# Optimization experiments

Measured on AMD Instinct MI355X. Metric: run time of the kernel, lower is better.

Reference implementation:

```python
"""One inference step of a 2-layer hybrid streaming encoder trunk (parallel gated branches).

Each layer is one sub-layer with sandwich RMSNorm and adaLN conditioning:
  shift, scale, gate = silu(c) @ W_ada + b_ada
  h   = RMSNorm_pre(x) * (1 + scale) + shift
  z   = h @ W_in   (single combined projection; columns partitioned among all branches)
  A: multi-scale trailing mean pooling minus token (4 groups, windows 2/4/8/16), per-group linear, per-channel scale
  B: spatial gating unit on 128-position chunks, u * (tril(W_s) LN(v) + b), 4 channel groups
  C: gated linear attention (GLA) with low-rank data-dependent decay, per-token causal, blocked form
  every branch output * silu(its own gate path) -> branch projection to D_MODEL
  m   = sum_i sigmoid(gm_i) * branch_i ;  out = m @ W_out
  x   = x + gate * RMSNorm_post(out)

Inputs:
  x_prompt (BATCH, SEQ, D_MODEL), x_sample (DEC_BATCH, DEC_SEQ, D_MODEL)
  state_pool (DEPTH, DEC_BATCH, POOL_HIST, D_A)      last 15 pooling-branch input rows
  state_gla  (DEPTH, DEC_BATCH, GLA_HEADS, GLA_DK, GLA_DV)  GLA recurrent state
  c_prompt (BATCH, D_MODEL), c_sample (DEC_BATCH, D_MODEL)
  weights stacked with a leading DEPTH axis.
Outputs (tuple):
  y_prompt          (BATCH, SEQ, D_MODEL)
  y_sample          (DEC_BATCH, DEC_SEQ, D_MODEL)
  new_pool_prompt   (DEPTH, BATCH, POOL_HIST, D_A)
  new_gla_prompt    (DEPTH, BATCH, GLA_HEADS, GLA_DK, GLA_DV)
  new_pool_sample   (DEPTH, DEC_BATCH, POOL_HIST, D_A)
  new_gla_sample    (DEPTH, DEC_BATCH, GLA_HEADS, GLA_DK, GLA_DV)
  new_sgu_v_sample  (DEPTH, DEC_BATCH, DEC_SEQ, D_B)   normalised v rows of the open 128-chunk
"""
import jax, jax.numpy as jnp
from jax import lax
import numpy as np

D_MODEL = 1024
BATCH = 8
SEQ = 2048
DEPTH = 2
DEC_BATCH = 8
DEC_SEQ = 64
PAST_LEN = 2048

CHUNK = 64
EPS = 1e-6
N_BRANCH = 3
POOL_WINDOWS = (2, 4, 8, 16)
POOL_GROUPS = 4
POOL_GW = D_MODEL // 8
D_A = POOL_GROUPS * POOL_GW
POOL_HIST = 16 - 1
SGU_LEN = 128
SGU_GROUPS = 4
D_B = D_MODEL // 2
SGU_GW = D_B // SGU_GROUPS
GLA_HEADS = 4
GLA_DK = D_MODEL // 2 // GLA_HEADS
GLA_DV = D_MODEL // GLA_HEADS
D_CK = GLA_HEADS * GLA_DK
D_CV = GLA_HEADS * GLA_DV
GLA_RANK = 16
GLA_NORMALIZER = 16.0
GLA_BLOCK = CHUNK // 4
SPLIT_SIZES = (D_A, D_A, D_B, D_B, D_B, D_CK, D_CK, D_CV, D_CV, GLA_RANK, N_BRANCH * D_MODEL)
D_IN = 2 * D_A + 3 * D_B + 2 * D_CK + 2 * D_CV + GLA_RANK + N_BRANCH * D_MODEL


def rmsnorm(x, g):
    xf = x.astype(jnp.float32)
    y = xf * lax.rsqrt(jnp.mean(xf * xf, axis=-1, keepdims=True) + EPS)
    return (y * g.astype(jnp.float32)).astype(x.dtype)


def layernorm(x, g):
    xf = x.astype(jnp.float32)
    mu = jnp.mean(xf, axis=-1, keepdims=True)
    xc = xf - mu
    y = xc * lax.rsqrt(jnp.mean(xc * xc, axis=-1, keepdims=True) + EPS)
    return (y * g.astype(jnp.float32)).astype(x.dtype)


def split_cols(z):
    idx = [int(i) for i in np.cumsum(SPLIT_SIZES)[:-1]]
    return jnp.split(z, idx, axis=-1)


def ada_modulation(c, w, b):
    mod = (jax.nn.silu(c) @ w + b)[:, None, :]
    shift, scale, gate = jnp.split(mod, 3, axis=-1)
    return shift, scale, gate


def pool_mixer(a, hist, pos0, pool_w, pool_scale):
    """a (B,T,D_A), hist (B,POOL_HIST,D_A) rows before a. Trailing means via cumulative sums."""
    B, T, _ = a.shape
    full = jnp.concatenate([hist, a], axis=1)
    ff = full.astype(jnp.float32)
    cs = jnp.concatenate([jnp.zeros((B, 1, D_A), jnp.float32), jnp.cumsum(ff, axis=1)], axis=1)
    end = cs[:, POOL_HIST + 1:]
    pos = pos0 + jnp.arange(T)
    means = []
    for gi, w in enumerate(POOL_WINDOWS):
        sl = slice(gi * POOL_GW, (gi + 1) * POOL_GW)
        start = cs[:, POOL_HIST + 1 - w: POOL_HIST + 1 - w + T, sl]
        cnt = jnp.minimum(w, pos + 1).astype(jnp.float32)[None, :, None]
        means.append((end[..., sl] - start) / cnt)
    d = (jnp.concatenate(means, axis=-1) - ff[:, POOL_HIST:]).astype(a.dtype)
    d = d.reshape(B, T, POOL_GROUPS, POOL_GW)
    y = jnp.einsum('btgc,gcd->btgd', d, pool_w).reshape(B, T, D_A) * pool_scale
    new_hist = full[:, -POOL_HIST:]
    return y, new_hist


def sgu_mixer(u, v, norm_g, w_s, b_s):
    """u, v (B,T,D_B); T frames start a 128-aligned chunk (T multiple of 128 or T <= 128)."""
    B, T, _ = v.shape
    L = min(T, SGU_LEN)
    nc = T // L
    vn = layernorm(v, norm_g)
    vr = vn.reshape(B, nc, L, SGU_GROUPS, SGU_GW)
    wm = jnp.tril(w_s[:, :L, :L])
    bias = b_s[:, :L].T[None, None, :, :, None]
    s = jnp.einsum('gij,bnjgc->bnigc', wm, vr) + bias
    return u * s.reshape(B, T, D_B), vn


def gla_scan(q, k, v, log_a, s0):
    """Per-token GLA: S_t = diag(a_t) S_{t-1} + k_t^T v_t, o_t = q_t S_t, swept in GLA_BLOCK blocks.
    q,k,log_a (B,T,H,DK), v (B,T,H,DV), s0 (B,H,DK,DV)."""
    B, T = q.shape[0], q.shape[1]
    pad = (-T) % GLA_BLOCK
    padt = lambda t: jnp.pad(t.astype(jnp.float32), ((0, 0), (0, pad), (0, 0), (0, 0)))

    def to_blocks(t):
        Tp, H, X = t.shape[1], t.shape[2], t.shape[3]
        return t.reshape(B, Tp // GLA_BLOCK, GLA_BLOCK, H, X).transpose(1, 0, 3, 2, 4)

    qb, kb, vb, gb = (to_blocks(padt(t)) for t in (q, k, v, log_a))
    mask = jnp.tril(jnp.ones((GLA_BLOCK, GLA_BLOCK), bool))[:, :, None]

    def step(S, inp):
        qi, ki, vi, gi = inp
        bc = jnp.cumsum(gi, axis=2)
        diff = bc[:, :, :, None, :] - bc[:, :, None, :, :]
        decay = jnp.where(mask, jnp.exp(jnp.where(mask, diff, 0.0)), 0.0)
        att = jnp.einsum('bhid,bhjd,bhijd->bhij', qi, ki, decay)
        o = jnp.einsum('bhij,bhjv->bhiv', att, vi) + jnp.einsum('bhid,bhdv->bhiv', qi * jnp.exp(bc), S)
        blast = bc[:, :, -1]
        kdec = ki * jnp.exp(blast[:, :, None, :] - bc)
        S = jnp.exp(blast)[..., None] * S + jnp.einsum('bhjd,bhjv->bhdv', kdec, vi)
        return S, o

    s_fin, ob = lax.scan(step, s0.astype(jnp.float32), (qb, kb, vb, gb))
    o = ob.transpose(1, 0, 3, 2, 4).reshape(B, T + pad, GLA_HEADS, GLA_DV)[:, :T]
    return o.astype(v.dtype), s_fin.astype(s0.dtype)


def mixer_layer(x, c, pool_hist, gla_state, pos0, lp):
    (ada_w, ada_b, pre_g, post_g, w_in, pool_w, pool_scale, sgu_g, sgu_w, sgu_b,
     wa2, ba, gla_g, w_oa, w_ob, w_oc, w_out) = lp
    B, T, _ = x.shape
    shift, scale, gate = ada_modulation(c, ada_w, ada_b)
    h = rmsnorm(x, pre_g) * (1.0 + scale) + shift
    z = h @ w_in
    a, g_a, u, v_b, g_b, q, k, v_c, g_c, z_lr, g_m = split_cols(z)
    y_a, new_hist = pool_mixer(a, pool_hist, pos0, pool_w, pool_scale)
    y_a = y_a * jax.nn.silu(g_a)
    y_b, v_rows = sgu_mixer(u, v_b, sgu_g, sgu_w, sgu_b)
    y_b = y_b * jax.nn.silu(g_b)
    log_a = jax.nn.log_sigmoid((z_lr @ wa2 + ba).astype(jnp.float32)) / GLA_NORMALIZER
    heads = lambda t, d: t.reshape(B, T, GLA_HEADS, d)
    o, new_state = gla_scan(heads(q, GLA_DK) * (GLA_DK ** -0.5), heads(k, GLA_DK),
                            heads(v_c, GLA_DV), heads(log_a, GLA_DK), gla_state)
    y_c = rmsnorm(o, gla_g).reshape(B, T, D_CV) * jax.nn.silu(g_c)
    gm = jax.nn.sigmoid(g_m)
    m = (gm[..., :D_MODEL] * (y_a @ w_oa)
         + gm[..., D_MODEL:2 * D_MODEL] * (y_b @ w_ob)
         + gm[..., 2 * D_MODEL:] * (y_c @ w_oc))
    out = m @ w_out
    x = x + gate * rmsnorm(out, post_g)
    return x, new_hist, new_state, v_rows


def setup_inputs(seed: int = 0) -> dict:
    key = jax.random.key(seed)
    ks = jax.random.split(key, 26)
    nrm = lambda k, shape, s: jax.random.normal(k, shape, jnp.float32) * s
    D = D_MODEL
    return {
        "x_prompt": nrm(ks[0], (BATCH, SEQ, D), 1.0),
        "x_sample": nrm(ks[1], (DEC_BATCH, DEC_SEQ, D), 1.0),
        "state_pool": nrm(ks[2], (DEPTH, DEC_BATCH, POOL_HIST, D_A), 1.0),
        "state_gla": nrm(ks[3], (DEPTH, DEC_BATCH, GLA_HEADS, GLA_DK, GLA_DV), 1.0),
        "c_prompt": nrm(ks[4], (BATCH, D), 1.0),
        "c_sample": nrm(ks[5], (DEC_BATCH, D), 1.0),
        "ada_w": nrm(ks[6], (DEPTH, D, 3 * D), 0.3 * D ** -0.5),
        "ada_b": nrm(ks[7], (DEPTH, 3 * D), 0.1),
        "pre_norm_g": 1.0 + nrm(ks[8], (DEPTH, D), 0.05),
        "post_norm_g": 1.0 + nrm(ks[9], (DEPTH, D), 0.05),
        "w_in": nrm(ks[10], (DEPTH, D, D_IN), D ** -0.5),
        "pool_w": nrm(ks[11], (DEPTH, POOL_GROUPS, POOL_GW, POOL_GW), POOL_GW ** -0.5),
        "pool_scale": 1.0 + nrm(ks[12], (DEPTH, D_A), 0.1),
        "sgu_norm_g": 1.0 + nrm(ks[13], (DEPTH, D_B), 0.05),
        "sgu_w": nrm(ks[14], (DEPTH, SGU_GROUPS, SGU_LEN, SGU_LEN), SGU_LEN ** -0.5),
        "sgu_b": 1.0 + nrm(ks[15], (DEPTH, SGU_GROUPS, SGU_LEN), 0.1),
        "gla_wa2": nrm(ks[16], (DEPTH, GLA_RANK, D_CK), GLA_RANK ** -0.5),
        "gla_ba": nrm(ks[17], (DEPTH, D_CK), 0.1),
        "gla_norm_g": 1.0 + nrm(ks[18], (DEPTH, GLA_DV), 0.05),
        "w_oa": nrm(ks[19], (DEPTH, D_A, D), D_A ** -0.5),
        "w_ob": nrm(ks[20], (DEPTH, D_B, D), D_B ** -0.5),
        "w_oc": nrm(ks[21], (DEPTH, D_CV, D), D_CV ** -0.5),
        "w_out": nrm(ks[22], (DEPTH, D, D), D ** -0.5),
    }


def reference(x_prompt, x_sample, state_pool, state_gla, c_prompt, c_sample,
              ada_w, ada_b, pre_norm_g, post_norm_g, w_in, pool_w, pool_scale,
              sgu_norm_g, sgu_w, sgu_b, gla_wa2, gla_ba, gla_norm_g,
              w_oa, w_ob, w_oc, w_out):
    params = (ada_w, ada_b, pre_norm_g, post_norm_g, w_in, pool_w, pool_scale,
              sgu_norm_g, sgu_w, sgu_b, gla_wa2, gla_ba, gla_norm_g,
              w_oa, w_ob, w_oc, w_out)
    xp, xs = x_prompt, x_sample
    bp = xp.shape[0]
    pool_p, gla_p, pool_s, gla_s, sgu_s = [], [], [], [], []
    for l in range(DEPTH):
        lp = tuple(p[l] for p in params)
        hist0 = jnp.zeros((bp, POOL_HIST, D_A), xp.dtype)
        s0 = jnp.zeros((bp, GLA_HEADS, GLA_DK, GLA_DV), state_gla.dtype)
        xp, hp, sp, _ = mixer_layer(xp, c_prompt, hist0, s0, 0, lp)
        xs, hs, ss, vs = mixer_layer(xs, c_sample, state_pool[l], state_gla[l], PAST_LEN, lp)
        pool_p.append(hp)
        gla_p.append(sp)
        pool_s.append(hs)
        gla_s.append(ss)
        sgu_s.append(vs)
    new_pool_prompt = jnp.stack(pool_p)
    new_gla_prompt = jnp.stack(gla_p)
    new_pool_sample = jnp.stack(pool_s)
    new_gla_sample = jnp.stack(gla_s)
    new_sgu_v_sample = jnp.stack(sgu_s)
    return (xp, xs, new_pool_prompt, new_gla_prompt, new_pool_sample, new_gla_sample, new_sgu_v_sample)
```

## Files before the change

### kernel.hip

```cpp
#include <hip/hip_runtime.h>
#include <cstdio>
#include <cstdint>

#ifndef MK_N_LAUNCHES
#define MK_N_LAUNCHES 1
#endif

namespace pg8 {
#define PG8_LAS __attribute__((address_space(3)))
typedef unsigned short bf16_t;
typedef short bf16x8 __attribute__((ext_vector_type(8)));
typedef float f32x4 __attribute__((ext_vector_type(4)));
typedef unsigned u32x4 __attribute__((ext_vector_type(4)));
constexpr int BM = 256, BK = 64, HALF = 128, HTB = HALF * BK * 2, STAGE_BYTES = 8 * HTB, NXCD = 8, WGM = 8;

__host__ __device__ __forceinline__ int lds_byte(int r, int c) { const int st = (r >> 4) * 2 + (c >> 5), rr = r & 15, cc = c & 31, ob = rr * 64 + cc * 2; return st * 1024 + (ob ^ (((ob >> 9) & 1) << 5)); }
__host__ __device__ __forceinline__ void stage_rc(int b, int& R, int& C) { const int st = b / 1024, sb = b % 1024, swz = sb ^ (((sb >> 9) & 1) << 5); R = (st >> 1) * 16 + swz / 64; C = (st & 1) * 32 + (swz % 64) / 2; }
__host__ __device__ __forceinline__ int perm32(int rho) { const int n = rho >> 4, i = rho & 15; return 8 * (i >> 2) + 4 * n + (i & 3); }

struct Unit { int pm, pn; };
struct Gemm { const bf16_t* A; const bf16_t* Bt; int lda, ldb, K; };

struct StaticOrder {
    int nM, nN, nwg, G, c;
    __host__ __device__ void init(int nM_, int nN_, int G_, int c_) { nM = nM_; nN = nN_; nwg = nM * nN; G = G_; c = c_; }
    __host__ __device__ bool next(int i, Unit& u) const {
        const long L = (long)i * G + c; if (L >= nwg) return false;
        int wgid = (int)L; { const int q = nwg / NXCD, r = nwg % NXCD, xcd = wgid % NXCD, off = wgid / NXCD; wgid = (xcd < r ? xcd * (q + 1) : r * (q + 1) + (xcd - r) * q) + off; }
        const int nig = WGM * nN, gid = wgid / nig, fm = gid * WGM, gsz = (nM - fm) < WGM ? (nM - fm) : WGM;
        u.pm = fm + ((wgid % nig) % gsz); u.pn = (wgid % nig) / gsz; return true;
    }
};

typedef float f32x2_t __attribute__((ext_vector_type(2))); typedef __bf16 bf16x2_t __attribute__((ext_vector_type(2)));
__device__ __forceinline__ unsigned cvt_pk_bf16(float lo, float hi) { f32x2_t v = {lo, hi}; bf16x2_t b = __builtin_convertvector(v, bf16x2_t); return __builtin_bit_cast(unsigned, b); }
__device__ __forceinline__ float bflo(unsigned w) { return __uint_as_float(w << 16); }
__device__ __forceinline__ float bfhi(unsigned w) { return __uint_as_float(w & 0xffff0000u); }
__device__ __forceinline__ float sigmoidf_(float x) { return __builtin_amdgcn_rcpf(1.0f + __builtin_amdgcn_exp2f(-1.4426950408889634f * x)); }

struct EpiZ {
    static constexpr bool PERM = true, AFTER_DRAIN = false, KHOOK = false;
    bf16_t* Z; int ldz; float* pool_p; float* pool_s;
    __device__ __forceinline__ void operator()(const f32x4 (&acc)[2][2][4][2], const Unit& u, int wr, int wc, int fr, int fq) const {
        const int row0 = u.pm * BM + wr * 64 + fr, col0 = u.pn * BM + wc * 32 + 8 * fq;
#pragma unroll
        for (int ai = 0; ai < 2; ++ai)
#pragma unroll
            for (int m = 0; m < 4; ++m) {
                const int r = row0 + ai * HALF + m * 16; bf16_t* rowp = Z + (size_t)r * ldz + col0;
                float* prow = nullptr;
                if (u.pn < 2) {
                    if (r < 16384) { const int t = r & 2047; if (t >= 2033) prow = pool_p + (size_t)((r >> 11) * 15 + (t - 2033)) * 512; }
                    else { const int rs = r - 16384, t = rs & 63; if (t >= 49) prow = pool_s + (size_t)((rs >> 6) * 15 + (t - 49)) * 512; }
                }
#pragma unroll
                for (int bj = 0; bj < 2; ++bj) {
                    const f32x4 v0 = acc[ai][bj][m][0], v1 = acc[ai][bj][m][1];
                    u32x4 w; w.x = cvt_pk_bf16(v0[0], v0[1]); w.y = cvt_pk_bf16(v0[2], v0[3]); w.z = cvt_pk_bf16(v1[0], v1[1]); w.w = cvt_pk_bf16(v1[2], v1[3]);
                    *(u32x4*)(rowp + bj * HALF) = w;
                    if (prow) { *(f32x4*)(prow + col0 + bj * HALF) = v0; *(f32x4*)(prow + col0 + bj * HALF + 4) = v1; }
                }
            }
    }
};
struct EpiGm {
    static constexpr bool PERM = true, AFTER_DRAIN = false, KHOOK = false;
    bf16_t* Z; int ldz;
    __device__ __forceinline__ void operator()(const f32x4 (&acc)[2][2][4][2], const Unit& u, int wr, int wc, int fr, int fq) const {
        const int row0 = u.pm * BM + wr * 64 + fr, col0 = u.pn * BM + wc * 32 + 8 * fq;
#pragma unroll
        for (int ai = 0; ai < 2; ++ai)
#pragma unroll
            for (int m = 0; m < 4; ++m) {
                bf16_t* rowp = Z + (size_t)(row0 + ai * HALF + m * 16) * ldz + col0;
#pragma unroll
                for (int bj = 0; bj < 2; ++bj) {
                    const f32x4 v0 = acc[ai][bj][m][0], v1 = acc[ai][bj][m][1];
// ... 152 lines not shown
#undef PG8_MMA
#undef PG8_WAIT_V
#undef PG8_WAIT_L
#undef PG8_BAR
#undef PG8_SCHED
}
}

constexpr int NWAVES = 8;
constexpr int DM = 1024, MP = 16384, MS = 512, MT = MP + MS;
constexpr int SEQ = 2048, DSEQ = 64, DEPTH = 2, NB = 8;
constexpr int D_IN = 8720;
constexpr int ZP = 5632;
constexpr int CA = 0, CU = 512, CVB = 1024, CQ = 1536, CK = 2048, CGC = 2560, CGA = 3584, CGB = 4096, CVC = 4608, CY = 3584;
constexpr int N1A = 5632, N1B = 3072, N1 = N1A + N1B;
constexpr float EPS = 1e-6f;
constexpr size_t O_YP = 0, O_YS = 16777216, O_PP = 17301504, O_GP = 17424384, O_PS = 19521536, O_GS = 19644416, O_SV = 21741568, O_END = 22265856;

constexpr size_t MiB = 1u << 20;
constexpr size_t WS_CTL = 0, CTL_ZERO_BYTES = 64 * 1024;
constexpr size_t WS_MOD = 1 * MiB;
constexpr size_t WS_SGUW = 1 * MiB + 512 * 1024;
constexpr size_t WS_PWT = 1 * MiB + 768 * 1024;
constexpr size_t WS_ZLR = 2 * MiB;
constexpr size_t WS_WLR = 3 * MiB + 512 * 1024;
constexpr size_t WS_WLRB = 3 * MiB + 640 * 1024;
constexpr size_t WS_W1 = 4 * MiB;
constexpr size_t WS_WCAT = 38 * MiB;
constexpr size_t WS_WOUT = 46 * MiB;
constexpr size_t WS_XN = 50 * MiB;
constexpr size_t WS_Z = 83 * MiB;
constexpr size_t WS_ABUF = WS_Z + (size_t)MT * ZP * 2;
constexpr size_t WS_DEC = WS_ABUF + (size_t)1056 * 5120;
constexpr size_t WS_END = WS_DEC + (size_t)1056 * 512;
static_assert(WS_ZLR + (size_t)MT * 16 * 4 <= WS_WLR && WS_W1 + (size_t)2 * N1 * 1024 * 2 <= WS_WCAT && WS_WCAT + (size_t)2 * 1024 * 2048 * 2 <= WS_WOUT && WS_WOUT + (size_t)2 * 1024 * 1024 * 2 <= WS_XN && WS_XN + (size_t)MT * 1024 * 2 <= WS_Z, "ws map");
constexpr int CW_TMO = 0, CW_BAR = 4096;

constexpr int RING_BYTES = 131072, LDSCTL_OFF = RING_BYTES, MISC_OFF = LDSCTL_OFF + 320, LDS_BYTES = 147456;

#define GAS __attribute__((address_space(1)))
#define LAS __attribute__((address_space(3)))
typedef unsigned short bf16;
typedef unsigned v4u __attribute__((ext_vector_type(4)));
typedef unsigned v2u __attribute__((ext_vector_type(2)));
typedef float f32x4 __attribute__((ext_vector_type(4)));
typedef GAS unsigned gu32;
#define RLX_AGENT __ATOMIC_RELAXED, __HIP_MEMORY_SCOPE_AGENT
#define LDS_WAIT() asm volatile("s_waitcnt lgkmcnt(0)" ::: "memory")
__device__ __forceinline__ unsigned f2bf(float f) { unsigned u = __builtin_bit_cast(unsigned, f); return (u + 0x7fffu + ((u >> 16) & 1u)) >> 16; }
__device__ __forceinline__ unsigned pk2(float lo, float hi) { return f2bf(lo) | (f2bf(hi) << 16); }
__device__ __forceinline__ float bf2f(bf16 v) { return __uint_as_float((unsigned)v << 16); }
__device__ __forceinline__ float siluf_(float x) { return x * __builtin_amdgcn_rcpf(1.0f + __expf(-x)); }

#define XB_TMO      128
#define XB_XCNT(j)  (256  + 64 * (j))
#define XB_XSUB(j)  (1280 + 64 * (j))
#define XB_XGEN(j)  (2304 + 64 * (j))
#define XB_TOP      3328
#define XB_TOPGEN   3392
#define XCD_BAR_WORDS 3456
#define XB_SPIN_CAP (1u << 18)
__device__ __forceinline__ unsigned xb_ld(unsigned* p)              { return __hip_atomic_load(p, __ATOMIC_RELAXED, __HIP_MEMORY_SCOPE_AGENT); }
__device__ __forceinline__ unsigned xb_add(unsigned* p, unsigned v) { return __hip_atomic_fetch_add(p, v, __ATOMIC_RELAXED, __HIP_MEMORY_SCOPE_AGENT); }
__device__ __forceinline__ unsigned xb_xcc_id() { return (unsigned)__builtin_amdgcn_s_getreg((3 << 11) | 20) & 0xFu; }
#define XB_SPIN(cond, bar) do { unsigned _sp = 0; while (cond) { __builtin_amdgcn_s_sleep(1); \
    if ((++_sp & 255u) == 0u) { if (xb_ld(&(bar)[XB_TMO])) break; if (_sp > XB_SPIN_CAP) { atomicAdd(&(bar)[XB_TMO], 1u); break; } } } } while (0)
struct XcdBarrier { unsigned* bar; unsigned x; volatile LAS unsigned* st; };
__device__ __forceinline__ XcdBarrier xcd_barrier_post(unsigned* bar, volatile LAS unsigned* st) {
    XcdBarrier b; b.bar = bar; b.x = xb_xcc_id(); b.st = st;
// ... 79 lines not shown
    if (n < 1024) return 1024 + (n - 512);
    if (n < 1536) return 1536 + (n - 1024);
    if (n < 2048) return 2560 + (n - 1536);
    if (n < 2560) return 3072 + (n - 2048);
    if (n < 3584) return 4608 + (n - 2560);
    if (n < 4096) return 512 + (n - 3584);
    if (n < 4608) return 2048 + (n - 4096);
    if (n < 5632) return 3584 + (n - 4608);
    return 5648 + (n - 5632);
}
__device__ __forceinline__ int batch_of_row(int m) { return m < MP ? (m >> 11) : 8 + ((m - MP) >> 6); }

__device__ __forceinline__ void xn_rows2(const float* xrow0, const float* g, const float* mod  , bf16* orow0, int lane) {
    f32x4 v[2][4]; float s[2];
#pragma unroll
    for (int r = 0; r < 2; ++r)
#pragma unroll
        for (int j = 0; j < 4; ++j) v[r][j] = ((const GAS f32x4*)(xrow0 + (size_t)r * DM) + lane)[64 * j];
#pragma unroll
    for (int r = 0; r < 2; ++r) { float a = 0.f;
#pragma unroll
        for (int j = 0; j < 4; ++j) a += (v[r][j].x * v[r][j].x + v[r][j].y * v[r][j].y) + (v[r][j].z * v[r][j].z + v[r][j].w * v[r][j].w);
        s[r] = a; }
    s[0] = wave_sum(s[0]); s[1] = wave_sum(s[1]);
#pragma unroll
    for (int j = 0; j < 4; ++j) {
        const int c = 4 * lane + 256 * j;
        const f32x4 gg = *(const f32x4*)(g + c), sh = *(const f32x4*)(mod + c), sc = *(const f32x4*)(mod + 1024 + c);
#pragma unroll
        for (int r = 0; r < 2; ++r) {
            const float rstd = 1.0f / sqrtf(s[r] * (1.f / DM) + EPS);
            const f32x4 h = (v[r][j] * rstd) * gg * (sc + 1.0f) + sh;
            ((GAS unsigned long long*)(orow0 + (size_t)r * DM) + lane)[64 * j] = (unsigned long long)pk2(h.x, h.y) | ((unsigned long long)pk2(h.z, h.w) << 32);
        }
    }
}

constexpr int NPH = 18;

__global__ void __launch_bounds__(NWAVES * 64, 2) mk_fwd(Args args) {
    extern __shared__ __attribute__((aligned(16))) unsigned char lds[];
    Frame F;
    F.lds = (LAS unsigned char*)lds;
    volatile LAS unsigned* MISC = (volatile LAS unsigned*)(F.lds + MISC_OFF);
    F.tid = threadIdx.x; F.lane = F.tid & 63; F.wave = __builtin_amdgcn_readfirstlane(F.tid >> 6);
    F.G = gridDim.x; { const int bx = blockIdx.x; F.vcu = (F.G % 8 == 0) ? (bx % 8) * (F.G / 8) + bx / 8 : bx; }
    typedef const Args __attribute__((address_space(4)))* KArgs;
    KArgs ka = (KArgs)__builtin_amdgcn_kernarg_segment_ptr();
    unsigned char* ws = args.ws;
    gu32* ctl = (gu32*)(ws + WS_CTL);
    for (int u = F.tid; u < (LDS_BYTES - LDSCTL_OFF) / 4; u += NWAVES * 64) ((LAS unsigned*)(F.lds + LDSCTL_OFF))[u] = 0u;
    __syncthreads();
    XcdBarrier bar; bar.bar = (unsigned*)(ctl + CW_BAR); bar.x = 0; bar.st = nullptr;
    if (MK_N_LAUNCHES == 1) bar = xcd_barrier_post((unsigned*)(ctl + CW_BAR), MISC + 8);
#define GRID_BAR() do { if (MK_N_LAUNCHES == 1) { xcd_barrier(bar); if (REPS(15) == 2) xcd_barrier(bar); } } while (0)
    const int lo = args.ph_lo, hi = args.ph_hi;
#ifndef ABLMASK
#define ABLMASK 0xffff
#endif
#define IN(k) (lo <= (k) && (k) < hi)
#define PHASE_BEGIN() do { F.tid = opq((int)threadIdx.x); F.lane = F.tid & 63; unsigned long long kp_ = (unsigned long long)__builtin_amdgcn_kernarg_segment_ptr(); asm volatile("" : "+s"(kp_)); \
        ka = (KArgs)kp_; ws = ka->ws; dout = ka->out; } while (0)
#define KON(b) ((ABLMASK >> (b)) & 1)
#ifndef DUPMASK
#define DUPMASK 0
#endif
// ... 62 lines not shown
        }
        GRID_BAR();
    }
    if (KON(1) && IN(1)) for (int rep_ = 0; rep_ < REPS(1); ++rep_) {
        PHASE_BEGIN();
        for (int m = 2 * gw; m < MT; m += 2 * NGW) {
            const float* xrow = m < MP ? ka->in[I_XP] + (size_t)m * DM : ka->in[I_XS] + (size_t)(m - MP) * DM;
            xn_rows2(xrow, ka->in[I_PREG], mod_all + (size_t)batch_of_row(m) * 3072, XN + (size_t)m * DM, F.lane);
        }
        GRID_BAR();
    }
    for (int l = 0; l < DEPTH; ++l) {
        const int pb = 2 + 8 * l;
        const float* mod_l = mod_all + (size_t)l * 16 * 3072;
        const bf16* W1 = (const bf16*)(ws + WS_W1) + (size_t)l * N1 * 1024;
        if (KON(2) && IN(pb + 0)) {
        PHASE_BEGIN();
            {
                const bf16* wl = (const bf16*)(ws + WS_WLRB) + (size_t)l * 16 * 1024;
                const int fr = F.lane & 15, fq = F.lane >> 4;
                for (int tile = gw; tile < MT / 16; tile += NGW) {
                    const bf16* ap = XN + (size_t)(16 * tile + fr) * DM + 8 * fq; const bf16* bp = wl + (size_t)fr * 1024 + 8 * fq;
                    pg8::f32x4 acc = {0.f, 0.f, 0.f, 0.f};
#pragma unroll 8
                    for (int s = 0; s < 32; ++s) {
                        const pg8::bf16x8 af = *(const GAS pg8::bf16x8*)(ap + 32 * s), bf = *(const GAS pg8::bf16x8*)(bp + 32 * s);
                        acc = __builtin_amdgcn_mfma_f32_16x16x32_bf16(af, bf, acc, 0, 0, 0);
                    }
#pragma unroll
                    for (int e = 0; e < 4; ++e) zlr[(size_t)(16 * tile + 4 * fq + e) * 16 + fr] = acc[e];
                }
            }
            __syncthreads();
            pg8::Gemm g{XN, W1, 1024, 1024, 1024}; pg8::StaticOrder S; S.init(MT / 256, N1A / 256, F.G, (int)blockIdx.x);
            pg8::EpiZ E{Z, ZP, dout + O_PP + (size_t)l * NB * 15 * 512, dout + O_PS + (size_t)l * NB * 15 * 512};
            for (int rep_ = 0; rep_ < REPS(2); ++rep_) pg8::gemm_phase<pg8::EpiZ, pg8::StaticOrder, true>(F.lds, g, S, E);
            GRID_BAR();
        }
        if (KON(3) && IN(pb + 1)) {
        PHASE_BEGIN();
            {
                LAS float* at = (LAS float*)F.lds;
                LAS unsigned char* DT = F.lds + 79 * 128 * 4;
                const int fr = F.lane & 15, fq = F.lane >> 4;
                for (int it = F.vcu; it < (MT / 64) * 4; it += F.G) {
                    const int tile = it >> 2, g = it & 3, w = 2 << g;
                    const int m0 = tile * 64; const bool smp = m0 >= MP;
                    const int bb = smp ? ((m0 - MP) >> 6) : (m0 >> 11), t0 = smp ? 0 : (m0 & 2047), pos0 = smp ? SEQ : 0;
                    for (int i = F.tid; i < 79 * 16; i += 512) {
                        const int ri = i >> 4, p = i & 15, t = t0 - 15 + ri; f32x4 v0 = {0.f, 0.f, 0.f, 0.f}, v1 = v0;
                        if (t >= 0) { const v4u raw = *(const GAS v4u*)(Z + (size_t)(m0 - 15 + ri) * ZP + CA + g * 128 + 8 * p);
                            v0 = (f32x4){pg8::bflo(raw.x), pg8::bfhi(raw.x), pg8::bflo(raw.y), pg8::bfhi(raw.y)}; v1 = (f32x4){pg8::bflo(raw.z), pg8::bfhi(raw.z), pg8::bflo(raw.w), pg8::bfhi(raw.w)}; }
                        else if (smp) { const float* sp = ka->in[I_SPOOL] + (((size_t)l * NB + bb) * 15 + (15 + t)) * 512 + g * 128 + 8 * p; v0 = *(const f32x4*)sp; v1 = *(const f32x4*)(sp + 4); }
                        *(LAS f32x4*)(at + ri * 128 + 8 * p) = v0; *(LAS f32x4*)(at + ri * 128 + 8 * p + 4) = v1;
                    }
                    __syncthreads();
                    {
                        const int tt = F.tid >> 3, c0 = 16 * (F.tid & 7);
                        const int pos = pos0 + t0 + tt; const float rc = 1.0f / (float)((pos + 1) < w ? (pos + 1) : w);
                        f32x4 s[4];
#pragma unroll
                        for (int q = 0; q < 4; ++q) s[q] = (f32x4){0.f, 0.f, 0.f, 0.f};
                        for (int k = 0; k < w; ++k) {
#pragma unroll
                            for (int q = 0; q < 4; ++q) s[q] += *(const LAS f32x4*)(at + (tt + 15 - k) * 128 + c0 + 4 * q);
                        }
                        unsigned pk[8];
#pragma unroll
                        for (int q = 0; q < 4; ++q) { const f32x4 a0 = *(const LAS f32x4*)(at + (tt + 15) * 128 + c0 + 4 * q); const f32x4 dd = s[q] * rc - a0; pk[2 * q] = pk2(dd.x, dd.y); pk[2 * q + 1] = pk2(dd.z, dd.w); }
// ... 258 lines not shown
                    __syncthreads();
                }
#pragma unroll
                for (int k2 = 0; k2 < 2; ++k2)
#pragma unroll
                    for (int i = 0; i < 4; ++i) sout[(size_t)(16 * (2 * rto + k2) + 4 * fq + i) * 256] = accS[k2][i];
#undef SC_LOAD
#undef SC_STORE
#undef SC_PUBLISH
            }
            GRID_BAR();
        }
        if (KON(4) && IN(pb + 3)) {
        PHASE_BEGIN();
            for (int m = 2 * gw; m < MT; m += 2 * NGW) {
                v2u raw[8], graw[8]; float ss[8];
#pragma unroll
                for (int q = 0; q < 8; ++q) { const size_t rb = (size_t)(m + (q >> 2)) * ZP + (q & 3) * 256 + 4 * F.lane; raw[q] = *(const GAS v2u*)(Z + rb + CVC); graw[q] = *(const GAS v2u*)(Z + rb + CGC); }
                const f32x4 gg = *(const f32x4*)(ka->in[I_GLAG] + l * 256 + 4 * F.lane);
#pragma unroll
                for (int q = 0; q < 8; ++q) { const float o0 = pg8::bflo(raw[q].x), o1 = pg8::bfhi(raw[q].x), o2 = pg8::bflo(raw[q].y), o3 = pg8::bfhi(raw[q].y); ss[q] = wave_sum((o0 * o0 + o1 * o1) + (o2 * o2 + o3 * o3)); }
#pragma unroll
                for (int q = 0; q < 8; ++q) {
                    const float rstd = 1.0f / sqrtf(ss[q] * (1.f / 256.f) + EPS);
                    v2u w; w.x = pk2(pg8::bflo(raw[q].x) * rstd * gg.x * siluf_(pg8::bflo(graw[q].x)), pg8::bfhi(raw[q].x) * rstd * gg.y * siluf_(pg8::bfhi(graw[q].x)));
                    w.y = pk2(pg8::bflo(raw[q].y) * rstd * gg.z * siluf_(pg8::bflo(graw[q].y)), pg8::bfhi(raw[q].y) * rstd * gg.w * siluf_(pg8::bfhi(graw[q].y)));
                    *(GAS v2u*)(Z + (size_t)(m + (q >> 2)) * ZP + CVC + (q & 3) * 256 + 4 * F.lane) = w;
                }
            }
            GRID_BAR();
        }
        if (KON(5) && IN(pb + 4)) {
        PHASE_BEGIN();
            pg8::Gemm g{XN, W1 + (size_t)N1A * 1024, 1024, 1024, 1024}; pg8::StaticOrder S; S.init(MT / 256, N1B / 256, F.G, (int)blockIdx.x);
            pg8::EpiGm E{Z, ZP};
            for (int rep_ = 0; rep_ < REPS(5); ++rep_) pg8::gemm_phase<pg8::EpiGm, pg8::StaticOrder, true>(F.lds, g, S, E);
            GRID_BAR();
        }
        if (KON(6) && IN(pb + 5)) {
        PHASE_BEGIN();
            pg8::Gemm g{Z + CY, (const bf16*)(ws + WS_WCAT) + (size_t)l * 1024 * 2048, ZP, 2048, 2048}; pg8::StaticOrder S; S.init(MT / 256, 4, F.G, (int)blockIdx.x);
            pg8::EpiMerge E{Z, ZP, XN, 1024};
            for (int rep_ = 0; rep_ < REPS(6); ++rep_) pg8::gemm_phase<pg8::EpiMerge, pg8::StaticOrder, true>(F.lds, g, S, E);
            GRID_BAR();
        }
        if (KON(7) && IN(pb + 6)) {
        PHASE_BEGIN();
            pg8::Gemm g{XN, (const bf16*)(ws + WS_WOUT) + (size_t)l * 1024 * 1024, 1024, 1024, 1024}; pg8::StaticOrder S; S.init(MT / 256, 4, F.G, (int)blockIdx.x);
            pg8::EpiF32 E{OUTF, 1024};
            for (int rep_ = 0; rep_ < REPS(7); ++rep_) pg8::gemm_phase<pg8::EpiF32, pg8::StaticOrder, true>(F.lds, g, S, E);
            GRID_BAR();
        }
        if (KON(8) && IN(pb + 7)) {
        PHASE_BEGIN();
            for (int m = 2 * gw; m < MT; m += 2 * NGW) {
                const float* xprev = (l == 0) ? (m < MP ? ka->in[I_XP] + (size_t)m * DM : ka->in[I_XS] + (size_t)(m - MP) * DM) : dout + (size_t)m * DM;
                const float* modb = mod_l + (size_t)batch_of_row(m) * 3072;
                f32x4 v[2][4], xp[2][4]; float s[2];
#pragma unroll
                for (int r = 0; r < 2; ++r)
#pragma unroll
                    for (int j = 0; j < 4; ++j) { v[r][j] = ((const GAS f32x4*)(OUTF + (size_t)(m + r) * DM) + F.lane)[64 * j]; xp[r][j] = ((const GAS f32x4*)(xprev + (size_t)r * DM) + F.lane)[64 * j]; }
#pragma unroll
                for (int r = 0; r < 2; ++r) { float a = 0.f;
#pragma unroll
                    for (int j = 0; j < 4; ++j) a += (v[r][j].x * v[r][j].x + v[r][j].y * v[r][j].y) + (v[r][j].z * v[r][j].z + v[r][j].w * v[r][j].w);
                    s[r] = a; }
                s[0] = wave_sum(s[0]); s[1] = wave_sum(s[1]);
                float s2[2] = {0.f, 0.f};
#pragma unroll
                for (int j = 0; j < 4; ++j) {
                    const int c = 4 * F.lane + 256 * j;
                    const f32x4 pg = *(const f32x4*)(ka->in[I_POSTG] + l * 1024 + c), gt = *(const f32x4*)(modb + 2048 + c);
#pragma unroll
                    for (int r = 0; r < 2; ++r) {
                        const float rstd = 1.0f / sqrtf(s[r] * (1.f / DM) + EPS);
                        v[r][j] = xp[r][j] + gt * ((v[r][j] * rstd) * pg);
                        *(f32x4*)(dout + (size_t)(m + r) * DM + c) = v[r][j];
                        s2[r] += (v[r][j].x * v[r][j].x + v[r][j].y * v[r][j].y) + (v[r][j].z * v[r][j].z + v[r][j].w * v[r][j].w);
                    }
                }
                if (l + 1 < DEPTH) {
                    s2[0] = wave_sum(s2[0]); s2[1] = wave_sum(s2[1]);
                    const float* modn = mod_all + ((size_t)(l + 1) * 16 + batch_of_row(m)) * 3072;
#pragma unroll
                    for (int j = 0; j < 4; ++j) {
                        const int c = 4 * F.lane + 256 * j;
                        const f32x4 gg = *(const f32x4*)(ka->in[I_PREG] + (l + 1) * 1024 + c), sh = *(const f32x4*)(modn + c), sc = *(const f32x4*)(modn + 1024 + c);
#pragma unroll
                        for (int r = 0; r < 2; ++r) {
                            const float rstd2 = 1.0f / sqrtf(s2[r] * (1.f / DM) + EPS);
                            const f32x4 hh = (v[r][j] * rstd2) * gg * (sc + 1.0f) + sh;
                            ((GAS unsigned long long*)(XN + (size_t)(m + r) * DM) + F.lane)[64 * j] = (unsigned long long)pk2(hh.x, hh.y) | ((unsigned long long)pk2(hh.z, hh.w) << 32);
                        }
                    }
                }
            }
            if (l + 1 < DEPTH) GRID_BAR();
        }
    }
#undef IN
#undef GRID_BAR
#undef mod_all
#undef zlr
#undef wlr_all
#undef XN
#undef Z
#undef OUTF
}

extern "C" void kernel_launch(void* const* d_in, const int* in_sizes, int n_in, void* d_out, int out_size, void* d_ws, size_t ws_size, hipStream_t stream) {
    static int grid = 0;
    if (grid == 0) {
        if (n_in != N_IN || out_size != (int)O_END || ws_size < WS_END) { fprintf(stderr, "kernel_launch: unexpected shapes: n_in %d out %d ws %zu (need %zu)\n", n_in, out_size, ws_size, (size_t)WS_END); grid = -1; return; }
        int dev = 0, cus = 0;
        if (hipGetDevice(&dev) != hipSuccess || hipDeviceGetAttribute(&cus, hipDeviceAttributeMultiprocessorCount, dev) != hipSuccess) { grid = -1; return; }
        if (hipFuncSetAttribute((const void*)mk_fwd, hipFuncAttributeMaxDynamicSharedMemorySize, LDS_BYTES) != hipSuccess) { grid = -1; return; }
        grid = cus;
    }
    if (grid < 0) return;
    (void)hipMemsetAsync((char*)d_ws + WS_CTL, 0, CTL_ZERO_BYTES, stream);
    Args a{};
    for (int i = 0; i < N_IN; ++i) a.in[i] = (const float*)d_in[i];
    a.out = (float*)d_out; a.ws = (unsigned char*)d_ws;
#if MK_N_LAUNCHES == 1
    a.ph_lo = 0; a.ph_hi = NPH; a.li = 0;
    hipLaunchKernelGGL(mk_fwd, dim3(grid), dim3(NWAVES * 64), LDS_BYTES, stream, a);
#else
#ifndef DUP_LO
// ... 10 lines not shown
```

Measured before the change: 1.684 ms.

## Split decode rows into dedicated split-K MFMA path with fused gate and post-norm

```diff
diff --git a/kernel.hip b/kernel.hip
--- a/kernel.hip
+++ b/kernel.hip
@@ -24,11 +24,21 @@
 struct StaticOrder {
     int nM, nN, nwg, G, c;
     __host__ __device__ void init(int nM_, int nN_, int G_, int c_) { nM = nM_; nN = nN_; nwg = nM * nN; G = G_; c = c_; }
-    __host__ __device__ bool next(int i, Unit& u) const {
-        const long L = (long)i * G + c; if (L >= nwg) return false;
+    __host__ __device__ bool next(int i, Unit& u) const { return map((long)i * G + c, u); }
+    __host__ __device__ bool map(long L, Unit& u) const {
+        if (L >= nwg) return false;
         int wgid = (int)L; { const int q = nwg / NXCD, r = nwg % NXCD, xcd = wgid % NXCD, off = wgid / NXCD; wgid = (xcd < r ? xcd * (q + 1) : r * (q + 1) + (xcd - r) * q) + off; }
         const int nig = WGM * nN, gid = wgid / nig, fm = gid * WGM, gsz = (nM - fm) < WGM ? (nM - fm) : WGM;
         u.pm = fm + ((wgid % nig) % gsz); u.pn = (wgid % nig) / gsz; return true;
+    }
+};
+struct OrderG1a {
+    StaticOrder P; int G, c;
+    __host__ __device__ void init(int G_, int c_) { P.init(64, 22, G_, c_); G = G_; c = c_; }
+    __host__ __device__ bool next(int i, Unit& u) const {
+        const long L = (long)i * G + c; if (L < 1408) return P.map(L, u);
+        const int j = (int)(L - 1408); if (j >= 68) return false;
+        u.pm = 64 + j / 34; u.pn = j % 34; return true;
     }
 };
 
@@ -40,9 +50,25 @@
 
 struct EpiZ {
     static constexpr bool PERM = true, AFTER_DRAIN = false, KHOOK = false;
-    bf16_t* Z; int ldz; float* pool_p; float* pool_s;
+    bf16_t* Z; int ldz; float* pool_p; float* pool_s; bf16_t* GMS;
     __device__ __forceinline__ void operator()(const f32x4 (&acc)[2][2][4][2], const Unit& u, int wr, int wc, int fr, int fq) const {
         const int row0 = u.pm * BM + wr * 64 + fr, col0 = u.pn * BM + wc * 32 + 8 * fq;
+        if (u.pn >= 22) {
+#pragma unroll
+            for (int ai = 0; ai < 2; ++ai)
+#pragma unroll
+                for (int m = 0; m < 4; ++m) {
+                    bf16_t* rowp = GMS + (size_t)(row0 + ai * HALF + m * 16 - 16384) * 3072 + (col0 - 22 * BM);
+#pragma unroll
+                    for (int bj = 0; bj < 2; ++bj) {
+                        const f32x4 v0 = acc[ai][bj][m][0], v1 = acc[ai][bj][m][1];
+                        u32x4 w; w.x = cvt_pk_bf16(sigmoidf_(v0[0]), sigmoidf_(v0[1])); w.y = cvt_pk_bf16(sigmoidf_(v0[2]), sigmoidf_(v0[3]));
+                        w.z = cvt_pk_bf16(sigmoidf_(v1[0]), sigmoidf_(v1[1])); w.w = cvt_pk_bf16(sigmoidf_(v1[2]), sigmoidf_(v1[3]));
+                        *(u32x4*)(rowp + bj * HALF) = w;
+                    }
+                }
+            return;
+        }
 #pragma unroll
         for (int ai = 0; ai < 2; ++ai)
 #pragma unroll
@@ -261,9 +287,13 @@
 constexpr size_t WS_Z = 83 * MiB;
 constexpr size_t WS_ABUF = WS_Z + (size_t)MT * ZP * 2;
 constexpr size_t WS_DEC = WS_ABUF + (size_t)1056 * 5120;
-constexpr size_t WS_END = WS_DEC + (size_t)1056 * 512;
+constexpr size_t WS_GMS = 271 * MiB;
+constexpr size_t WS_OUTS = 274 * MiB;
+constexpr size_t WS_MB = 276 * MiB;
+constexpr size_t WS_END = WS_MB + (size_t)MT * 1024 * 2;
+static_assert(WS_DEC + (size_t)1056 * 512 <= WS_GMS && WS_GMS + (size_t)512 * 3072 * 2 <= WS_OUTS && WS_OUTS + (size_t)512 * 1024 * 4 <= WS_MB, "ws map 2");
 static_assert(WS_ZLR + (size_t)MT * 16 * 4 <= WS_WLR && WS_W1 + (size_t)2 * N1 * 1024 * 2 <= WS_WCAT && WS_WCAT + (size_t)2 * 1024 * 2048 * 2 <= WS_WOUT && WS_WOUT + (size_t)2 * 1024 * 1024 * 2 <= WS_XN && WS_XN + (size_t)MT * 1024 * 2 <= WS_Z, "ws map");
-constexpr int CW_TMO = 0, CW_BAR = 4096;
+constexpr int CW_TMO = 0, CW_BAR = 4096, CW_SPAN = 8192;
 
 constexpr int RING_BYTES = 131072, LDSCTL_OFF = RING_BYTES, MISC_OFF = LDSCTL_OFF + 320, LDS_BYTES = 147456;
 
@@ -409,6 +439,63 @@
             const float rstd = 1.0f / sqrtf(s[r] * (1.f / DM) + EPS);
             const f32x4 h = (v[r][j] * rstd) * gg * (sc + 1.0f) + sh;
             ((GAS unsigned long long*)(orow0 + (size_t)r * DM) + lane)[64 * j] = (unsigned long long)pk2(h.x, h.y) | ((unsigned long long)pk2(h.z, h.w) << 32);
+        }
+    }
+}
+
+
+typedef float f32x16 __attribute__((ext_vector_type(16)));
+template <int KLEN> __device__ __forceinline__ f32x16 piece_mma(const bf16* aptr, const bf16* bptr) {
+    f32x16 acc;
+#pragma unroll
+    for (int i = 0; i < 16; ++i) acc[i] = 0.f;
+#pragma unroll 1
+    for (int blk = 0; blk < KLEN / 128; ++blk) {
+        pg8::bf16x8 a[8], b[8];
+#pragma unroll
+        for (int i = 0; i < 8; ++i) { a[i] = *(const GAS pg8::bf16x8*)(aptr + 128 * blk + 8 * i); b[i] = *(const GAS pg8::bf16x8*)(bptr + 128 * blk + 8 * i); }
+#pragma unroll
+        for (int i = 0; i < 8; ++i) acc = __builtin_amdgcn_mfma_f32_32x32x16_bf16(b[i], a[i], acc, 0, 0, 0);
+    }
+    return acc;
+}
+__device__ __forceinline__ void rowpost2(const float* orow0, const float* xprev0, const float* modb, const float* postg, float* xout0, bool has_next, const float* modn, const float* pregn, bf16* xn0, int lane) {
+    f32x4 v[2][4], xp[2][4]; float s[2];
+#pragma unroll
+    for (int r = 0; r < 2; ++r)
+#pragma unroll
+        for (int j = 0; j < 4; ++j) { v[r][j] = ((const GAS f32x4*)(orow0 + (size_t)r * DM) + lane)[64 * j]; xp[r][j] = ((const GAS f32x4*)(xprev0 + (size_t)r * DM) + lane)[64 * j]; }
+#pragma unroll
+    for (int r = 0; r < 2; ++r) { float a = 0.f;
+#pragma unroll
+        for (int j = 0; j < 4; ++j) a += (v[r][j].x * v[r][j].x + v[r][j].y * v[r][j].y) + (v[r][j].z * v[r][j].z + v[r][j].w * v[r][j].w);
+        s[r] = a; }
+    s[0] = wave_sum(s[0]); s[1] = wave_sum(s[1]);
+    float s2[2] = {0.f, 0.f};
+#pragma unroll
+    for (int j = 0; j < 4; ++j) {
+        const int c = 4 * lane + 256 * j;
+        const f32x4 pg = *(const f32x4*)(postg + c), gt = *(const f32x4*)(modb + 2048 + c);
+#pragma unroll
+        for (int r = 0; r < 2; ++r) {
+            const float rstd = 1.0f / sqrtf(s[r] * (1.f / DM) + EPS);
+            v[r][j] = xp[r][j] + gt * ((v[r][j] * rstd) * pg);
+            *(f32x4*)(xout0 + (size_t)r * DM + c) = v[r][j];
+            s2[r] += (v[r][j].x * v[r][j].x + v[r][j].y * v[r][j].y) + (v[r][j].z * v[r][j].z + v[r][j].w * v[r][j].w);
+        }
+    }
+    if (has_next) {
+        s2[0] = wave_sum(s2[0]); s2[1] = wave_sum(s2[1]);
+#pragma unroll
+        for (int j = 0; j < 4; ++j) {
+            const int c = 4 * lane + 256 * j;
+            const f32x4 gg = *(const f32x4*)(pregn + c), sh = *(const f32x4*)(modn + c), sc = *(const f32x4*)(modn + 1024 + c);
+#pragma unroll
+            for (int r = 0; r < 2; ++r) {
+                const float rstd2 = 1.0f / sqrtf(s2[r] * (1.f / DM) + EPS);
+                const f32x4 hh = (v[r][j] * rstd2) * gg * (sc + 1.0f) + sh;
+                ((GAS unsigned long long*)(xn0 + (size_t)r * DM) + lane)[64 * j] = (unsigned long long)pk2(hh.x, hh.y) | ((unsigned long long)pk2(hh.z, hh.w) << 32);
+            }
         }
     }
 }
@@ -537,9 +624,9 @@
                 }
             }
             __syncthreads();
-            pg8::Gemm g{XN, W1, 1024, 1024, 1024}; pg8::StaticOrder S; S.init(MT / 256, N1A / 256, F.G, (int)blockIdx.x);
-            pg8::EpiZ E{Z, ZP, dout + O_PP + (size_t)l * NB * 15 * 512, dout + O_PS + (size_t)l * NB * 15 * 512};
-            for (int rep_ = 0; rep_ < REPS(2); ++rep_) pg8::gemm_phase<pg8::EpiZ, pg8::StaticOrder, true>(F.lds, g, S, E);
+            pg8::Gemm g{XN, W1, 1024, 1024, 1024}; pg8::OrderG1a S; S.init(F.G, (int)blockIdx.x);
+            pg8::EpiZ E{Z, ZP, dout + O_PP + (size_t)l * NB * 15 * 512, dout + O_PS + (size_t)l * NB * 15 * 512, (bf16*)(ws + WS_GMS)};
+            pg8::gemm_phase<pg8::EpiZ, pg8::OrderG1a, true>(F.lds, g, S, E);
             GRID_BAR();
         }
         if (KON(3) && IN(pb + 1)) {
@@ -864,69 +951,87 @@
         }
         if (KON(5) && IN(pb + 4)) {
         PHASE_BEGIN();
-            pg8::Gemm g{XN, W1 + (size_t)N1A * 1024, 1024, 1024, 1024}; pg8::StaticOrder S; S.init(MT / 256, N1B / 256, F.G, (int)blockIdx.x);
+            pg8::Gemm g{XN, W1 + (size_t)N1A * 1024, 1024, 1024, 1024}; pg8::StaticOrder S; S.init(MP / 256, N1B / 256, F.G, (int)blockIdx.x);
             pg8::EpiGm E{Z, ZP};
-            for (int rep_ = 0; rep_ < REPS(5); ++rep_) pg8::gemm_phase<pg8::EpiGm, pg8::StaticOrder, true>(F.lds, g, S, E);
+            pg8::gemm_phase<pg8::EpiGm, pg8::StaticOrder, true>(F.lds, g, S, E);
             GRID_BAR();
         }
         if (KON(6) && IN(pb + 5)) {
         PHASE_BEGIN();
-            pg8::Gemm g{Z + CY, (const bf16*)(ws + WS_WCAT) + (size_t)l * 1024 * 2048, ZP, 2048, 2048}; pg8::StaticOrder S; S.init(MT / 256, 4, F.G, (int)blockIdx.x);
-            pg8::EpiMerge E{Z, ZP, XN, 1024};
-            for (int rep_ = 0; rep_ < REPS(6); ++rep_) pg8::gemm_phase<pg8::EpiMerge, pg8::StaticOrder, true>(F.lds, g, S, E);
+            bf16* MB = (bf16*)(ws + WS_MB);
+            {
+                const int rp = F.vcu >> 4, cp = F.vcu & 15, ms0 = MP + 32 * rp, n0 = 64 * cp;
+                const int r = F.lane & 31, h = F.lane >> 5, ctw = F.wave & 1, kq = F.wave >> 1, br = kq < 2 ? kq : 2;
+                const f32x16 acc = piece_mma<512>(Z + (size_t)(ms0 + r) * ZP + CY + 512 * kq + 64 * h, (const bf16*)(ws + WS_WCAT) + (size_t)l * 1024 * 2048 + (size_t)(n0 + 32 * ctw + r) * 2048 + 512 * kq + 64 * h);
+                LAS float* red = (LAS float*)F.lds;
+                const bf16* gp = (const bf16*)(ws + WS_GMS) + (size_t)(ms0 - MP + r) * 3072 + br * 1024 + n0 + 32 * ctw + 4 * h;
+#pragma unroll
+                for (int q = 0; q < 4; ++q) {
+                    const v2u g = *(const GAS v2u*)(gp + 8 * q);
+                    const f32x4 pv = {acc[4 * q] * pg8::bflo(g.x), acc[4 * q + 1] * pg8::bfhi(g.x), acc[4 * q + 2] * pg8::bflo(g.y), acc[4 * q + 3] * pg8::bfhi(g.y)};
+                    *(LAS f32x4*)(red + (F.wave * 32 + r) * 32 + 8 * q + 4 * h) = pv;
+                }
+                __syncthreads();
+                { const int c2 = F.tid >> 8, tok = (F.tid >> 3) & 31, n4 = (F.tid & 7) * 4; f32x4 s = {0.f, 0.f, 0.f, 0.f};
+#pragma unroll
+                    for (int k2 = 0; k2 < 4; ++k2) s += *(const LAS f32x4*)(red + ((2 * k2 + c2) * 32 + tok) * 32 + n4);
+                    v2u o; o.x = pk2(s.x, s.y); o.y = pk2(s.z, s.w);
+                    *(GAS v2u*)(MB + (size_t)(ms0 + tok) * 1024 + n0 + 32 * c2 + n4) = o; }
+                __syncthreads();
+            }
+            pg8::Gemm g{Z + CY, (const bf16*)(ws + WS_WCAT) + (size_t)l * 1024 * 2048, ZP, 2048, 2048}; pg8::StaticOrder S; S.init(MP / 256, 4, F.G, (int)blockIdx.x);
+            pg8::EpiMerge E{Z, ZP, MB, 1024};
+            pg8::gemm_phase<pg8::EpiMerge, pg8::StaticOrder, true>(F.lds, g, S, E);
             GRID_BAR();
         }
         if (KON(7) && IN(pb + 6)) {
         PHASE_BEGIN();
-            pg8::Gemm g{XN, (const bf16*)(ws + WS_WOUT) + (size_t)l * 1024 * 1024, 1024, 1024, 1024}; pg8::StaticOrder S; S.init(MT / 256, 4, F.G, (int)blockIdx.x);
+            const bf16* MB = (const bf16*)(ws + WS_MB);
+            {
+                const int rp = F.vcu >> 4, cp = F.vcu & 15, ms0 = MP + 32 * rp, n0 = 64 * cp;
+                const int r = F.lane & 31, h = F.lane >> 5, ctw = F.wave & 1, kq = F.wave >> 1;
+                const f32x16 acc = piece_mma<256>(MB + (size_t)(ms0 + r) * 1024 + 256 * kq + 64 * h, (const bf16*)(ws + WS_WOUT) + (size_t)l * 1024 * 1024 + (size_t)(n0 + 32 * ctw + r) * 1024 + 256 * kq + 64 * h);
+                LAS float* red = (LAS float*)F.lds; LAS unsigned* flag = (LAS unsigned*)(F.lds + 40960);
+                float* OUTS = (float*)(ws + WS_OUTS);
+#pragma unroll
+                for (int q = 0; q < 4; ++q) *(LAS f32x4*)(red + (F.wave * 32 + r) * 32 + 8 * q + 4 * h) = (f32x4){acc[4 * q], acc[4 * q + 1], acc[4 * q + 2], acc[4 * q + 3]};
+                __syncthreads();
+                { const int c2 = F.tid >> 8, tok = (F.tid >> 3) & 31, n4 = (F.tid & 7) * 4; f32x4 s = {0.f, 0.f, 0.f, 0.f};
+#pragma unroll
+                    for (int k2 = 0; k2 < 4; ++k2) s += *(const LAS f32x4*)(red + ((2 * k2 + c2) * 32 + tok) * 32 + n4);
+                    *(GAS f32x4*)(OUTS + (size_t)(ms0 - MP + tok) * 1024 + n0 + 32 * c2 + n4) = s; }
+                asm volatile("s_waitcnt vmcnt(0)" ::: "memory");
+                __syncthreads();
+                if (F.tid == 0) {
+                    __builtin_amdgcn_fence(__ATOMIC_RELEASE, "agent");
+                    asm volatile("s_waitcnt vmcnt(0)" ::: "memory");
+                    const unsigned old = __hip_atomic_fetch_add((unsigned*)(ws + WS_CTL) + CW_SPAN + 64 * (16 * l + rp), 1u, __ATOMIC_RELAXED, __HIP_MEMORY_SCOPE_AGENT);
+                    if (old == 15u) { __builtin_amdgcn_fence(__ATOMIC_ACQUIRE, "agent"); asm volatile("s_waitcnt vmcnt(0)" ::: "memory"); }
+                    *flag = (old == 15u) ? 1u : 0u;
+                }
+                __syncthreads();
+                if (*flag) {
+#pragma unroll 1
+                    for (int i = 0; i < 2; ++i) {
+                        const int m = ms0 + 4 * F.wave + 2 * i;
+                        const float* xprev = (l == 0) ? ka->in[I_XS] + (size_t)(m - MP) * DM : dout + (size_t)m * DM;
+                        rowpost2(OUTS + (size_t)(m - MP) * DM, xprev, mod_l + (size_t)batch_of_row(m) * 3072, ka->in[I_POSTG] + l * 1024, dout + (size_t)m * DM, l + 1 < DEPTH,
+                                 mod_all + ((size_t)(l + 1 < DEPTH ? l + 1 : l) * 16 + batch_of_row(m)) * 3072, ka->in[I_PREG] + (l + 1 < DEPTH ? l + 1 : l) * 1024, XN + (size_t)m * DM, F.lane);
+                    }
+                }
+                __syncthreads();
+            }
+            pg8::Gemm g{MB, (const bf16*)(ws + WS_WOUT) + (size_t)l * 1024 * 1024, 1024, 1024, 1024}; pg8::StaticOrder S; S.init(MP / 256, 4, F.G, (int)blockIdx.x);
             pg8::EpiF32 E{OUTF, 1024};
-            for (int rep_ = 0; rep_ < REPS(7); ++rep_) pg8::gemm_phase<pg8::EpiF32, pg8::StaticOrder, true>(F.lds, g, S, E);
+            pg8::gemm_phase<pg8::EpiF32, pg8::StaticOrder, true>(F.lds, g, S, E);
             GRID_BAR();
         }
         if (KON(8) && IN(pb + 7)) {
         PHASE_BEGIN();
-            for (int m = 2 * gw; m < MT; m += 2 * NGW) {
-                const float* xprev = (l == 0) ? (m < MP ? ka->in[I_XP] + (size_t)m * DM : ka->in[I_XS] + (size_t)(m - MP) * DM) : dout + (size_t)m * DM;
-                const float* modb = mod_l + (size_t)batch_of_row(m) * 3072;
-                f32x4 v[2][4], xp[2][4]; float s[2];
-#pragma unroll
-                for (int r = 0; r < 2; ++r)
-#pragma unroll
-                    for (int j = 0; j < 4; ++j) { v[r][j] = ((const GAS f32x4*)(OUTF + (size_t)(m + r) * DM) + F.lane)[64 * j]; xp[r][j] = ((const GAS f32x4*)(xprev + (size_t)r * DM) + F.lane)[64 * j]; }
-#pragma unroll
-                for (int r = 0; r < 2; ++r) { float a = 0.f;
-#pragma unroll
-                    for (int j = 0; j < 4; ++j) a += (v[r][j].x * v[r][j].x + v[r][j].y * v[r][j].y) + (v[r][j].z * v[r][j].z + v[r][j].w * v[r][j].w);
-                    s[r] = a; }
-                s[0] = wave_sum(s[0]); s[1] = wave_sum(s[1]);
-                float s2[2] = {0.f, 0.f};
-#pragma unroll
-                for (int j = 0; j < 4; ++j) {
-                    const int c = 4 * F.lane + 256 * j;
-                    const f32x4 pg = *(const f32x4*)(ka->in[I_POSTG] + l * 1024 + c), gt = *(const f32x4*)(modb + 2048 + c);
-#pragma unroll
-                    for (int r = 0; r < 2; ++r) {
-                        const float rstd = 1.0f / sqrtf(s[r] * (1.f / DM) + EPS);
-                        v[r][j] = xp[r][j] + gt * ((v[r][j] * rstd) * pg);
-                        *(f32x4*)(dout + (size_t)(m + r) * DM + c) = v[r][j];
-                        s2[r] += (v[r][j].x * v[r][j].x + v[r][j].y * v[r][j].y) + (v[r][j].z * v[r][j].z + v[r][j].w * v[r][j].w);
-                    }
-                }
-                if (l + 1 < DEPTH) {
-                    s2[0] = wave_sum(s2[0]); s2[1] = wave_sum(s2[1]);
-                    const float* modn = mod_all + ((size_t)(l + 1) * 16 + batch_of_row(m)) * 3072;
-#pragma unroll
-                    for (int j = 0; j < 4; ++j) {
-                        const int c = 4 * F.lane + 256 * j;
-                        const f32x4 gg = *(const f32x4*)(ka->in[I_PREG] + (l + 1) * 1024 + c), sh = *(const f32x4*)(modn + c), sc = *(const f32x4*)(modn + 1024 + c);
-#pragma unroll
-                        for (int r = 0; r < 2; ++r) {
-                            const float rstd2 = 1.0f / sqrtf(s2[r] * (1.f / DM) + EPS);
-                            const f32x4 hh = (v[r][j] * rstd2) * gg * (sc + 1.0f) + sh;
-                            ((GAS unsigned long long*)(XN + (size_t)(m + r) * DM) + F.lane)[64 * j] = (unsigned long long)pk2(hh.x, hh.y) | ((unsigned long long)pk2(hh.z, hh.w) << 32);
-                        }
-                    }
-                }
+            for (int m = 2 * gw; m < MP; m += 2 * NGW) {
+                const float* xprev = (l == 0) ? ka->in[I_XP] + (size_t)m * DM : dout + (size_t)m * DM;
+                rowpost2(OUTF + (size_t)m * DM, xprev, mod_l + (size_t)batch_of_row(m) * 3072, ka->in[I_POSTG] + l * 1024, dout + (size_t)m * DM, l + 1 < DEPTH,
+                         mod_all + ((size_t)(l + 1 < DEPTH ? l + 1 : l) * 16 + batch_of_row(m)) * 3072, ka->in[I_PREG] + (l + 1 < DEPTH ? l + 1 : l) * 1024, XN + (size_t)m * DM, F.lane);
             }
             if (l + 1 < DEPTH) GRID_BAR();
         }
```

After: 1.609 ms. 4.5% less time.
